# Kernel optimization log

Hardware: AMD Instinct MI355X
Metric: run time of the kernel (lower is better)

Reference implementation:

```python
import math
import jax, jax.numpy as jnp
from jax import lax

D_MODEL = 1024
BATCH = 4
SEQ = 8192
DEPTH = 2

GRID_W = 64
CTX_LEN = 256
N_BRANCH = 4
BRANCH_WIDTH = 256
POOL_WIDTH = 256
POOL_GROUPS = 4
POOL_GROUP_DIM = POOL_WIDTH // POOL_GROUPS
POOL_WINDOWS = (2, 4, 8, 16)
NA_HEADS = 4
NA_HEAD_DIM = 64
NA_WIDTH = NA_HEADS * NA_HEAD_DIM
NA_ROWS = 8
NA_COLS = 16
DIFF_HEADS = 4
DIFF_HEAD_DIM = 32
DIFF_QK_WIDTH = DIFF_HEADS * 2 * DIFF_HEAD_DIM
DIFF_V_WIDTH = DIFF_HEADS * 2 * DIFF_HEAD_DIM
MLA_HEADS = 4
MLA_NOPE_DIM = 64
MLA_ROPE_DIM = 32
MLA_V_DIM = 64
MLA_Q_RANK = 256
MLA_KV_RANK = 128
FFN_HIDDEN = 2816
N_ADA = 9
ROPE_BASE = 10000.0
Q_BLOCK = 128
NORM_EPS = 1e-6
NEG_INF = -1e30
MIX_SPLITS = (POOL_WIDTH, NA_WIDTH, NA_WIDTH, NA_WIDTH, DIFF_QK_WIDTH, DIFF_QK_WIDTH, DIFF_V_WIDTH, MLA_Q_RANK, MLA_KV_RANK, MLA_ROPE_DIM, N_BRANCH * D_MODEL)
MIX_IN_WIDTH = sum(MIX_SPLITS)


def rmsnorm(x, g):
    xf = x.astype(jnp.float32)
    y = xf * lax.rsqrt(jnp.mean(xf * xf, axis=-1, keepdims=True) + NORM_EPS)
    return (y * g.astype(jnp.float32)).astype(x.dtype)


def modulate(xn, shift, scale):
    return xn * (1 + scale) + shift


def swiglu(x, w_in, w_out):
    a, b = jnp.split(x @ w_in, 2, axis=-1)
    return (jax.nn.silu(a) * b) @ w_out


def split_heads(t, h):
    b, n, _ = t.shape
    return t.reshape(b, n, h, -1).transpose(0, 2, 1, 3)


def merge_heads(t):
    b, h, n, d = t.shape
    return t.transpose(0, 2, 1, 3).reshape(b, n, h * d)


def split_mix(proj):
    points, acc = [], 0
    for w in MIX_SPLITS[:-1]:
        acc += w
        points.append(acc)
    return jnp.split(proj, points, axis=-1)


def rope_tables(n, rot_dim):
    t = jnp.arange(n, dtype=jnp.int32)
    pos = jnp.stack([t // GRID_W, t % GRID_W], axis=0).astype(jnp.float32)
    half = rot_dim // 2
    inv = ROPE_BASE ** (-jnp.arange(0, half, 2, dtype=jnp.float32) / half)
    ang = pos[:, :, None] * inv
    return jnp.cos(ang), jnp.sin(ang)


def apply_axial_rope(x, cos, sin):
    half = x.shape[-1] // 2
    quarter = half // 2
    outs = []
    for a in range(2):
        xa = x[..., a * half:(a + 1) * half].astype(jnp.float32)
        x1, x2 = xa[..., :quarter], xa[..., quarter:]
        outs.append(x1 * cos[a] - x2 * sin[a])
        outs.append(x1 * sin[a] + x2 * cos[a])
    return jnp.concatenate(outs, axis=-1).astype(x.dtype)


def sweep_query_blocks(fn, q, axis):
    n = q.shape[axis]
    nb = n // Q_BLOCK
    qb = q.reshape(q.shape[:axis] + (nb, Q_BLOCK) + q.shape[axis + 1:])
    qb = jnp.moveaxis(qb, axis, 0)
    out = lax.map(fn, qb)
    out = jnp.moveaxis(out, 0, 2)
    return out.reshape(out.shape[:2] + (n, out.shape[-1]))


def softmax_attend(q, k, v, scale):
    s = jnp.einsum('bhqd,bhkd->bhqk', q, k).astype(jnp.float32) * scale
    p = jax.nn.softmax(s, axis=-1).astype(v.dtype)
    return jnp.einsum('bhqk,bhkd->bhqd', p, v)


def centred_mean_minus_self(u, w):
    n = u.shape[1]
    cs = jnp.cumsum(u.astype(jnp.float32), axis=1)
    cs = jnp.pad(cs, ((0, 0), (1, 0), (0, 0)))
    i = jnp.arange(n)
    lo = jnp.clip(i - w // 2, 0, n)
    hi = jnp.clip(i - w // 2 + w, 0, n)
    cnt = (hi - lo).astype(jnp.float32)
    mean = (cs[:, hi] - cs[:, lo]) / cnt[None, :, None]
    return mean.astype(u.dtype) - u


def pool_mixer(u, w_grp, scale):
    b, n, _ = u.shape
    ug = u.reshape(b, n, POOL_GROUPS, POOL_GROUP_DIM)
    pooled = jnp.stack([centred_mean_minus_self(ug[:, :, g], w) for g, w in enumerate(POOL_WINDOWS)], axis=2)
    y = jnp.einsum('bngc,gce->bnge', pooled, w_grp).reshape(b, n, POOL_WIDTH)
    return y * scale


def neighbourhood_attention(q, k, v, kc, vc, rpb):
    b, h, n, dh = q.shape
    rows = n // GRID_W
    kr = min(NA_ROWS, rows)
    scale = dh ** -0.5
    r = jnp.arange(rows)
    key_rows = jnp.clip(r - kr // 2, 0, rows - kr)[:, None] + jnp.arange(kr)[None, :]
    j = jnp.arange(GRID_W)
    col_start = jnp.clip(j - NA_COLS // 2, 0, GRID_W - NA_COLS)
    col_ok = (j[None, :] >= col_start[:, None]) & (j[None, :] < col_start[:, None] + NA_COLS)
    dr = key_rows - r[:, None]
    dc = jnp.clip(j[None, :] - j[:, None] + NA_COLS - 1, 0, 2 * NA_COLS - 2)
    bias = jnp.take(rpb[:, dr + NA_ROWS - 1], dc, axis=-1).astype(jnp.float32)
    bias = jnp.where(col_ok, bias, NEG_INF).transpose(0, 1, 3, 2, 4)
    qg = q.reshape(b, h, rows, GRID_W, dh)
    kg = k.reshape(b, h, rows, GRID_W, dh)[:, :, key_rows]
    vg = v.reshape(b, h, rows, GRID_W, dh)[:, :, key_rows]
    s_loc = jnp.einsum('bhrqd,bhrikd->bhrqik', qg, kg).astype(jnp.float32) * scale + bias[None]
    s_ctx = jnp.einsum('bhrqd,bhld->bhrql', qg, kc).astype(jnp.float32) * scale
    n_loc = kr * GRID_W
    s = jnp.concatenate([s_loc.reshape(b, h, rows, GRID_W, n_loc), s_ctx], axis=-1)
    p = jax.nn.softmax(s, axis=-1).astype(v.dtype)
    p_loc = p[..., :n_loc].reshape(b, h, rows, GRID_W, kr, GRID_W)
    out = jnp.einsum('bhrqik,bhrikd->bhrqd', p_loc, vg) + jnp.einsum('bhrql,bhld->bhrqd', p[..., n_loc:], vc)
    return out.reshape(b, h, n, dh)


def diff_heads(t):
    b, n, _ = t.shape
    return t.reshape(b, n, DIFF_HEADS, 2, DIFF_HEAD_DIM).transpose(0, 2, 3, 1, 4)


def diff_attend(q, k, v, lam):
    s = jnp.einsum('bhcqd,bhckd->bhcqk', q, k).astype(jnp.float32) * DIFF_HEAD_DIM ** -0.5
    p = jax.nn.softmax(s, axis=-1)
    w = (p[:, :, 0] - lam * p[:, :, 1]).astype(v.dtype)
    return jnp.einsum('bhqk,bhke->bhqe', w, v)


def mla_project(qa, kva, kr, lp, rope):
    q = split_heads(rmsnorm(qa, lp['mla_q_norm_g']) @ lp['mla_w_qb'], MLA_HEADS)
    kv = split_heads(rmsnorm(kva, lp['mla_kv_norm_g']) @ lp['mla_w_kvb'], MLA_HEADS)
    q_nope, q_rope = q[..., :MLA_NOPE_DIM], q[..., MLA_NOPE_DIM:]
    k_nope, v = kv[..., :MLA_NOPE_DIM], kv[..., MLA_NOPE_DIM:]
    kr = kr[:, None]
    if rope is not None:
        q_rope = apply_axial_rope(q_rope, *rope)
        kr = apply_axial_rope(kr, *rope)
    q = jnp.concatenate([q_nope, q_rope], axis=-1)
    k = jnp.concatenate([k_nope, jnp.broadcast_to(kr, k_nope.shape[:-1] + (MLA_ROPE_DIM,))], axis=-1)
    return q, k, v


def merge_branches(ys, gate, w_branch, w_out):
    b, n, _ = gate.shape
    g = jax.nn.sigmoid(gate).reshape(b, n, N_BRANCH, D_MODEL)
    merged = g[:, :, 0] * (ys[0] @ w_branch[0])
    for i in range(1, N_BRANCH):
        merged = merged + g[:, :, i] * (ys[i] @ w_branch[i])
    return merged @ w_out


def token_mixing(u, uc, lp, lam_init, rope_diff, rope_mla, ctx_out):
    (a_pool, a_nq, a_nk, a_nv, a_dq, a_dk, a_dv, a_mq, a_mkv, a_mkr, a_gate) = split_mix(u @ lp['mix_w_in'])
    (c_pool, c_nq, c_nk, c_nv, c_dq, c_dk, c_dv, c_mq, c_mkv, c_mkr, c_gate) = split_mix(uc @ lp['mix_w_in'])
    y_pool = pool_mixer(a_pool, lp['pool_w'], lp['pool_scale'])
    nk_c, nv_c = split_heads(c_nk, NA_HEADS), split_heads(c_nv, NA_HEADS)
    y_na = merge_heads(neighbourhood_attention(split_heads(a_nq, NA_HEADS), split_heads(a_nk, NA_HEADS), split_heads(a_nv, NA_HEADS), nk_c, nv_c, lp['na_rpb']))
    dl = lp['diff_lambda'].astype(jnp.float32)
    lam = jnp.exp(jnp.sum(dl[0] * dl[1])) - jnp.exp(jnp.sum(dl[2] * dl[3])) + lam_init
    dq = apply_axial_rope(diff_heads(a_dq), *rope_diff)
    dk = apply_axial_rope(diff_heads(a_dk), *rope_diff)
    dv = split_heads(a_dv, DIFF_HEADS)
    dq_c, dk_c, dv_c = diff_heads(c_dq), diff_heads(c_dk), split_heads(c_dv, DIFF_HEADS)
    dk_all = jnp.concatenate([dk, dk_c], axis=3)
    dv_all = jnp.concatenate([dv, dv_c], axis=2)
    d_out = sweep_query_blocks(lambda qb: diff_attend(qb, dk_all, dv_all, lam), dq, axis=3)
    def diff_post(o):
        return merge_heads(rmsnorm(o, lp['diff_subln_g']) * (1.0 - lam_init))
    y_diff = diff_post(d_out)
    mla_scale = (MLA_NOPE_DIM + MLA_ROPE_DIM) ** -0.5
    mq, mk, mv = mla_project(a_mq, a_mkv, a_mkr, lp, rope_mla)
    mq_c, mk_c, mv_c = mla_project(c_mq, c_mkv, c_mkr, lp, None)
    mk_all = jnp.concatenate([mk, mk_c], axis=2)
    mv_all = jnp.concatenate([mv, mv_c], axis=2)
    y_mla = merge_heads(sweep_query_blocks(lambda qb: softmax_attend(qb, mk_all, mv_all, mla_scale), mq, axis=2))
    y = merge_branches([y_pool, y_na, y_diff, y_mla], a_gate, lp['branch_w_out'], lp['mix_w_out'])
    if not ctx_out:
        return y, None
    yc_pool = pool_mixer(c_pool, lp['pool_w'], lp['pool_scale'])
    yc_na = merge_heads(softmax_attend(split_heads(c_nq, NA_HEADS), nk_c, nv_c, NA_HEAD_DIM ** -0.5))
    yc_diff = diff_post(diff_attend(dq_c, dk_c, dv_c, lam))
    yc_mla = merge_heads(softmax_attend(mq_c, mk_c, mv_c, mla_scale))
    yc = merge_branches([yc_pool, yc_na, yc_diff, yc_mla], c_gate, lp['branch_w_out'], lp['mix_w_out'])
    return y, yc


def trunk_layer(h, hc, ada_lat, ada_ctx, lp, lam_init, rope_diff, rope_mla, ctx_out):
    m = jnp.split(ada_lat[:, None, :], N_ADA, axis=-1)
    mc = jnp.split(ada_ctx[None, :], N_ADA, axis=-1)

    def ffn_update(t, mod, sub, ffn_idx):
        tn = modulate(rmsnorm(t, lp['norm_g'][sub]), mod[3 * sub], mod[3 * sub + 1])
        return t + 0.5 * mod[3 * sub + 2] * swiglu(tn, lp['ffn_w_in'][ffn_idx], lp['ffn_w_out'][ffn_idx])

    h = ffn_update(h, m, 0, 0)
    hc = ffn_update(hc, mc, 0, 0)
    u = modulate(rmsnorm(h, lp['norm_g'][1]), m[3], m[4])
    uc = modulate(rmsnorm(hc, lp['norm_g'][1]), mc[3], mc[4])
    y, yc = token_mixing(u, uc, lp, lam_init, rope_diff, rope_mla, ctx_out)
    h = h + m[5] * y
    h = ffn_update(h, m, 2, 1)
    if ctx_out:
        hc = hc + mc[5] * yc
        hc = ffn_update(hc, mc, 2, 1)
    return h, hc


def setup_inputs(seed: int = 0) -> dict:
    key = jax.random.key(seed)
# ... rest of the reference not shown
```

## Files before the change

### kernel.hip

```cpp
#include <hip/hip_runtime.h>
#include <hip/hip_cooperative_groups.h>
#include <cstdio>
namespace cg = cooperative_groups;

#define LAS __attribute__((address_space(3)))
typedef unsigned short bf16_t;
typedef short bf16x8 __attribute__((ext_vector_type(8)));
typedef short s16x4 __attribute__((ext_vector_type(4)));
typedef float f32x4 __attribute__((ext_vector_type(4)));
typedef float f32x16 __attribute__((ext_vector_type(16)));
typedef unsigned u32x4 __attribute__((ext_vector_type(4)));
typedef unsigned u32x2 __attribute__((ext_vector_type(2)));

#ifndef PROBE_Q
#define PROBE_Q (-1)
#endif
#ifndef N_LAUNCH_MODE
#define N_LAUNCH_MODE 1
#endif

constexpr int RL = 32768, RA = 33792, FH = 2816;
constexpr int PJW = 2304;
constexpr int C_NQ = 256, C_NK = 512, C_NV = 768, C_DQ = 1024, C_DK = 1280, C_DV = 1536, C_MQ = 1792, C_MKV = 2048, C_MKR = 2176;
constexpr float LOG2E = 1.4426950408889634f;
// ... 337 lines not shown
    static constexpr bool HOOK = false;
    static constexpr bool PERM = true;
    bf16_t *MQ, *MK, *MV; const float* RSTD; const float2* RT;
    __device__ __forceinline__ void operator()(const f32x4 (&acc)[2][2][4][2], const Unit& u, int wr, int wc, int fr, int fq) const {
        { const int t_ = opaque_tid(); wr = t_ >> 8; wc = (t_ >> 6) & 3; fr = t_ & 15; fq = (t_ >> 4) & 3; }
        const int row0 = u.pm * 256 + wr * 64 + fr;
#pragma unroll
        for (int bj = 0; bj < 2; ++bj) {
            const int cg0 = u.pn * 256 + bj * 128 + wc * 32;
            if (cg0 >= 896) continue;
#pragma unroll
            for (int ai = 0; ai < 2; ++ai)
#pragma unroll
                for (int m = 0; m < 4; ++m) {
                    __builtin_amdgcn_sched_barrier(0);
                    const int row = row0 + ai * 128 + m * 16;
                    float v[8];
                    if (cg0 < 384) {
                        const float rs = RSTD[row * 2];
#pragma unroll
                        for (int n = 0; n < 2; ++n)
#pragma unroll
                            for (int j = 0; j < 4; ++j) v[4 * n + j] = acc[ai][bj][m][n][j] * rs;
                        const int d0 = cg0 % 96;
                        if (d0 == 64) {
                            const bool lat = row < RL; const int t = row & 8191; const int pos = (fq >> 1) ? (t & 63) : (t >> 6); const bool isx2 = fq & 1;
#pragma unroll
                            for (int e = 0; e < 8; ++e) {
                                const float pr = shflx(v[e], 16);
                                const float2 cs = RT[pos * 8 + e];
                                const float r = isx2 ? (pr * cs.y + v[e] * cs.x) : (v[e] * cs.x - pr * cs.y);
                                v[e] = lat ? r : v[e];
                            }
                        }
                        u32x4 w; w.x = cvt_pk_bf16(v[0], v[1]); w.y = cvt_pk_bf16(v[2], v[3]); w.z = cvt_pk_bf16(v[4], v[5]); w.w = cvt_pk_bf16(v[6], v[7]);
                        *(u32x4*)(MQ + (size_t)row * 384 + cg0 + 8 * fq) = w;
                    } else {
                        const float rs = RSTD[row * 2 + 1];
#pragma unroll
                        for (int n = 0; n < 2; ++n)
#pragma unroll
                            for (int j = 0; j < 4; ++j) v[4 * n + j] = acc[ai][bj][m][n][j] * rs;
                        const int cp = cg0 - 384, hd = cp >> 7, d0 = cp & 127;
                        u32x4 w; w.x = cvt_pk_bf16(v[0], v[1]); w.y = cvt_pk_bf16(v[2], v[3]); w.z = cvt_pk_bf16(v[4], v[5]); w.w = cvt_pk_bf16(v[6], v[7]);
                        if (d0 < 64) *(u32x4*)(MK + (size_t)row * 384 + hd * 96 + d0 + 8 * fq) = w;
                        else *(u32x4*)(MV + (size_t)row * 256 + hd * 64 + (d0 - 64) + 8 * fq) = w;
                    }
                }
        }
    }
};
struct EpiMerge {
    static constexpr bool PERM = true, HOOK = true;
    const unsigned char* G8; bf16_t* MG;
    __device__ __forceinline__ void hook(f32x4 (&acc)[2][2][4][2], const Unit& u, int nb, int wr, int wc, int fr, int fq) const {
        { const int t_ = opaque_tid(); wr = t_ >> 8; wc = (t_ >> 6) & 3; fr = t_ & 15; fq = (t_ >> 4) & 3; }
        const int row0 = u.pm * 256 + wr * 64 + fr, c0 = u.pn * 256 + wc * 32 + 8 * fq;
#pragma unroll
        for (int ai = 0; ai < 2; ++ai) {
            u32x2 ga[4][2], gb[4][2];
#pragma unroll
            for (int m = 0; m < 4; ++m)
#pragma unroll
                for (int bj = 0; bj < 2; ++bj) { const int row = row0 + ai * 128 + m * 16, c = c0 + bj * 128;
                    ga[m][bj] = *(const u32x2*)(G8 + g8_off(row, (nb - 1) * 1024 + c)); gb[m][bj] = *(const u32x2*)(G8 + g8_off(row, nb * 1024 + c)); }
#pragma unroll
            for (int m = 0; m < 4; ++m)
#pragma unroll
                for (int bj = 0; bj < 2; ++bj)
#pragma unroll
                    for (int e = 0; e < 8; ++e) { const unsigned qa = ((e < 4 ? ga[m][bj].x : ga[m][bj].y) >> (8 * (e & 3))) & 255u, qb = ((e < 4 ? gb[m][bj].x : gb[m][bj].y) >> (8 * (e & 3))) & 255u;
                        acc[ai][bj][m][e >> 2][e & 3] *= ((float)qa + 0.5f) * fast_rcp((float)qb + 0.5f); }
            __builtin_amdgcn_sched_barrier(0);
        }
    }
    __device__ __forceinline__ void operator()(const f32x4 (&acc)[2][2][4][2], const Unit& u, int wr, int wc, int fr, int fq) const {
        { const int t_ = opaque_tid(); wr = t_ >> 8; wc = (t_ >> 6) & 3; fr = t_ & 15; fq = (t_ >> 4) & 3; }
        const int row0 = u.pm * 256 + wr * 64 + fr, c0 = u.pn * 256 + wc * 32 + 8 * fq;
#pragma unroll
        for (int ai = 0; ai < 2; ++ai) {
            u32x2 gq[4][2];
#pragma unroll
            for (int m = 0; m < 4; ++m)
#pragma unroll
                for (int bj = 0; bj < 2; ++bj) gq[m][bj] = *(const u32x2*)(G8 + g8_off(row0 + ai * 128 + m * 16, 3 * 1024 + c0 + bj * 128));
#pragma unroll
            for (int m = 0; m < 4; ++m)
#pragma unroll
                for (int bj = 0; bj < 2; ++bj) {
                    const int row = row0 + ai * 128 + m * 16, c = c0 + bj * 128;
                    float v[8];
#pragma unroll
                    for (int e = 0; e < 8; ++e) { const unsigned q = ((e < 4 ? gq[m][bj].x : gq[m][bj].y) >> (8 * (e & 3))) & 255u; v[e] = ((float)q + 0.5f) * (1.0f / 256.0f) * acc[ai][bj][m][e >> 2][e & 3]; }
                    u32x4 w; w.x = cvt_pk_bf16(v[0], v[1]); w.y = cvt_pk_bf16(v[2], v[3]); w.z = cvt_pk_bf16(v[4], v[5]); w.w = cvt_pk_bf16(v[6], v[7]);
                    *(u32x4*)(MG + (size_t)row * 1024 + c) = w;
                }
            __builtin_amdgcn_sched_barrier(0);
        }
    }
};

template <class F>
__device__ __forceinline__ void wt_rows64(bf16_t* dst, int K, F srcval, int ldd, int kbeg, int kend) {
    if (ldd == 0) ldd = K;
    if (kend > K) kend = K;
    const int tid_ = opaque_tid(); const int nl = tid_ & 63, kq = tid_ >> 6;
    for (int k0 = kbeg + kq * 8; k0 < kend; k0 += 64) {
        float v[8];
#pragma unroll
        for (int j = 0; j < 8; ++j) v[j] = srcval(nl, k0 + j);
        u32x4 w; w.x = cvt_pk_bf16(v[0], v[1]); w.y = cvt_pk_bf16(v[2], v[3]); w.z = cvt_pk_bf16(v[4], v[5]); w.w = cvt_pk_bf16(v[6], v[7]);
        *(u32x4*)(dst + (size_t)nl * ldd + k0) = w;
    }
}

__device__ void layer_prep_phase(PK p, int l, LAS unsigned char* lds) {
    unsigned char* ws = p->ws;
    const int nW = 1648, nItems = nW + (l == 0 ? 288 + 1 : 0);
    for (int it2 = opaque_bid(); it2 < nItems; it2 += opaque_gdim()) {
        int it, kbeg = 0, kend = 1 << 30;
        if (it2 < 704) { it = it2 >> 2; kbeg = (it2 & 3) * 256; kend = kbeg + 256; }
        else if (it2 < 1056) { const int q = it2 - 704; it = 176 + q / 11; kbeg = (q % 11) * 256; kend = kbeg + 256; }
        else if (it2 < 1456) { const int q = it2 - 1056; it = 208 + (q >> 2); kbeg = (q & 3) * 256; kend = kbeg + 256; }
        else if (it2 < 1520) { const int q = it2 - 1456; it = 308 + (q >> 2); kbeg = (q & 3) * 256; kend = kbeg + 256; }
        else if (it2 < 1568) { it = 324 + (it2 - 1520); }
        else if (it2 < 1632) { const int q = it2 - 1568; it = 372 + (q >> 2); kbeg = (q & 3) * 64; kend = kbeg + 64; }
        else if (it2 < 1648) { it = 388 + (it2 - 1632); }
        else it = 404 + (it2 - 1648);
        if (it < 176) {
            const int f = it / 88, j = it % 88; const float* src = p->ffn_w_in + ((size_t)(l * 2 + f) * 1024) * 5632;
            bf16_t* dst = (bf16_t*)(ws + OFF_W1) + ((size_t)f * 5632 + j * 64) * 1024;
            wt_rows64(dst, 1024, [&](int nl, int k) { const int np = j * 64 + nl, pn = np >> 8, wi = np & 255; const int col = wi < 128 ? pn * 128 + wi : FH + pn * 128 + (wi - 128); return src[(size_t)k * 5632 + col]; }, 0, kbeg, kend);
        } else if (it < 208) {
            const int q = it - 176, f = q / 16, j = q % 16; const float* src = p->ffn_w_out + ((size_t)(l * 2 + f) * FH) * 1024;
            bf16_t* dst = (bf16_t*)(ws + OFF_W2) + ((size_t)f * 1024 + j * 64) * FH;
            wt_rows64(dst, FH, [&](int nl, int k) { return src[(size_t)k * 1024 + j * 64 + nl]; }, 0, kbeg, kend);
        } else if (it < 308) {
            const int j = it - 208; const float* src = p->mix_w_in + (size_t)l * 1024 * 6304;
            bf16_t* dst = (bf16_t*)(ws + OFF_WM) + (size_t)j * 64 * 1024;
            wt_rows64(dst, 1024, [&](int nl, int k) { const int np = j * 64 + nl; const int col = np < 2208 ? np : (np < 2304 ? -1 : np - 96); return col < 0 ? 0.f : src[(size_t)k * 6304 + col]; }, 0, kbeg, kend);
        } else if (it < 324) {
            const int j = it - 308; const float* src = p->mix_w_out + (size_t)l * 1024 * 1024;
            bf16_t* dst = (bf16_t*)(ws + OFF_WO) + (size_t)j * 64 * 1024;
            wt_rows64(dst, 1024, [&](int nl, int k) { return src[(size_t)k * 1024 + j * 64 + nl]; }, 0, kbeg, kend);
        } else if (it < 372) {
            const int q = it - 324, bi = 1 + q / 16, j = q % 16; const float* src = p->branch_w_out + ((size_t)(l * 4 + bi) * 256) * 1024;
            bf16_t* dst = (bf16_t*)(ws + OFF_WB) + (size_t)j * 64 * 1024 + bi * 256;
            wt_rows64(dst, 256, [&](int nl, int k) { return src[(size_t)k * 1024 + j * 64 + nl]; }, 1024, kbeg, kend);
        } else if (it < 388) {
            const int j = it - 372; const float* wb = p->branch_w_out + ((size_t)(l * 4) * 256) * 1024; const float* pw = p->pool_w + (size_t)l * 4 * 64 * 64; const float* ps = p->pool_scale + l * 256;
            bf16_t* dst = (bf16_t*)(ws + OFF_WB) + (size_t)j * 64 * 1024;
            wt_rows64(dst, 256, [&](int nl, int k) { const int gI = k >> 6, n = j * 64 + nl; const float* pr = pw + (size_t)k * 64; float s = 0.f;
                for (int e = 0; e < 64; ++e) s += pr[e] * ps[gI * 64 + e] * wb[(size_t)(gI * 64 + e) * 1024 + n]; return s; }, 1024, kbeg, kend);
        } else if (it < 404) {
            const int j = it - 388; const float* wq = p->mla_w_qb + (size_t)l * 256 * 384; const float* wk = p->mla_w_kvb + (size_t)l * 128 * 512;
            const float* gq = p->mla_q_norm_g + l * 256; const float* gk = p->mla_kv_norm_g + l * 128;
            bf16_t* dst = (bf16_t*)(ws + OFF_WL) + (size_t)j * 64 * 384;
            wt_rows64(dst, 384, [&](int nl, int k) { const int n = j * 64 + nl;
                if (n < 384) return k < 256 ? gq[k] * wq[(size_t)k * 384 + n] : 0.f;
                if (n < 896) return k >= 256 ? gk[k - 256] * wk[(size_t)(k - 256) * 512 + (n - 384)] : 0.f;
                return 0.f; }, 0, kbeg, kend);
        } else if (it < 404 + 288) {
            const int q = it - 404, ll = q / 144, cb = q % 144;
            LAS float* sc = (LAS float*)lds;
            LAS float* red = (LAS float*)(lds + 5 * 1024 * 4);
            __syncthreads();
            for (int i = opaque_tid(); i < 5 * 1024; i += 512) { const int r = i >> 10, k = i & 1023; const float cv = r < 4 ? p->c[r * 1024 + k] : p->c_ctx[k]; sc[i] = cv * sigmoidf_(cv); }
            __syncthreads();
            const int jl = opaque_tid() & 63, kg = opaque_tid() >> 6; const int col = cb * 64 + jl;
            const float* wsrc = p->ada_w + (size_t)ll * 1024 * 9216 + col;
            float a0 = 0.f, a1 = 0.f, a2 = 0.f, a3 = 0.f, a4 = 0.f;
            for (int k = kg * 128; k < kg * 128 + 128; ++k) { const float wv = wsrc[(size_t)k * 9216]; a0 += sc[k] * wv; a1 += sc[1024 + k] * wv; a2 += sc[2048 + k] * wv; a3 += sc[3072 + k] * wv; a4 += sc[4096 + k] * wv; }
            red[(kg * 5 + 0) * 64 + jl] = a0; red[(kg * 5 + 1) * 64 + jl] = a1; red[(kg * 5 + 2) * 64 + jl] = a2; red[(kg * 5 + 3) * 64 + jl] = a3; red[(kg * 5 + 4) * 64 + jl] = a4;
            __syncthreads();
            if (opaque_tid() < 320) { const int r = opaque_tid() >> 6; float s = p->ada_b[ll * 9216 + col];
                for (int q2 = 0; q2 < 8; ++q2) s += red[(q2 * 5 + r) * 64 + jl];
                ((float*)(ws + OFF_MOD))[(size_t)(ll * 5 + r) * 9216 + col] = s; }
        } else {
            for (int i = opaque_tid(); i < 1024; i += 512) { const int pos = i >> 3, fi = i & 7; const float inv = exp2f(-(float)fi * 0.125f * 13.287712379549449f); const float ang = (float)pos * inv;
                ((float2*)(ws + OFF_ROPE))[i] = make_float2(cosf(ang), sinf(ang)); }
        }
    }
}

__device__ void norm_mod_phase(const float* srcL, const float* srcC, float* cpyL, float* cpyC, const float* g, const float* mod, bf16_t* TN, int nrows, const float* pb, int nsl) {
    const int tid_ = opaque_tid(); const int lane = tid_ & 63, gw = opaque_bid() * 8 + (tid_ >> 6), nw = opaque_gdim() * 8;
    for (int row = gw; row < nrows; row += nw) {
        const bool lat = row < RL;
        const float* sp = lat ? srcL + (size_t)row * 1024 : srcC + (size_t)(row - RL) * 1024;
        const float* mp = mod + (lat ? (row >> 13) : 4) * 9216;
        f32x4 v[4]; float ss = 0.f;
#pragma unroll
        for (int j = 0; j < 4; ++j) v[j] = *(const f32x4*)(sp + 256 * j + 4 * lane);
        if (!lat && nsl > 0) {
            for (int sl = 0; sl < nsl; ++sl) { const float* pp = pb + ((size_t)sl * 1024 + (row - RL)) * 1024;
#pragma unroll
                for (int j = 0; j < 4; ++j) v[j] += *(const f32x4*)(pp + 256 * j + 4 * lane); }
            float* wp = (float*)sp;
#pragma unroll
            for (int j = 0; j < 4; ++j) *(f32x4*)(wp + 256 * j + 4 * lane) = v[j];
        }
#pragma unroll
        for (int j = 0; j < 4; ++j) ss += v[j][0] * v[j][0] + v[j][1] * v[j][1] + v[j][2] * v[j][2] + v[j][3] * v[j][3];
        if (cpyL) { float* cp = lat ? cpyL + (size_t)row * 1024 : cpyC + (size_t)(row - RL) * 1024;
#pragma unroll
            for (int j = 0; j < 4; ++j) *(f32x4*)(cp + 256 * j + 4 * lane) = v[j]; }
        ss = wave_sum(ss);
        const float rstd = rsqrtf(ss * (1.0f / 1024.0f) + NEPS);
#pragma unroll
        for (int j = 0; j < 4; ++j) {
            const int col = 256 * j + 4 * lane;
            const f32x4 gg = *(const f32x4*)(g + col), sh = *(const f32x4*)(mp + col), sc = *(const f32x4*)(mp + 1024 + col);
            float o[4];
#pragma unroll
            for (int e = 0; e < 4; ++e) o[e] = (v[j][e] * rstd * gg[e]) * (1.0f + sc[e]) + sh[e];
            u32x2 w; w.x = cvt_pk_bf16(o[0], o[1]); w.y = cvt_pk_bf16(o[2], o[3]);
            *(u32x2*)(TN + (size_t)row * 1024 + col) = w;
        }
    }
}
__device__ void final_norm_phase(float* H, const float* g) {
    const int tid_ = opaque_tid(); const int lane = tid_ & 63, gw = opaque_bid() * 8 + (tid_ >> 6), nw = opaque_gdim() * 8;
    for (int row = gw; row < RL; row += nw) {
        float* sp = H + (size_t)row * 1024; f32x4 v[4]; float ss = 0.f;
#pragma unroll
        for (int j = 0; j < 4; ++j) { v[j] = *(const f32x4*)(sp + 256 * j + 4 * lane); ss += v[j][0] * v[j][0] + v[j][1] * v[j][1] + v[j][2] * v[j][2] + v[j][3] * v[j][3]; }
        ss = wave_sum(ss);
        const float rstd = rsqrtf(ss * (1.0f / 1024.0f) + NEPS);
#pragma unroll
        for (int j = 0; j < 4; ++j) { const f32x4 gg = *(const f32x4*)(g + 256 * j + 4 * lane); *(f32x4*)(sp + 256 * j + 4 * lane) = v[j] * rstd * gg; }
    }
}

__device__ void prep_phase(PK p) {
    unsigned char* ws = p->ws;
    bf16_t* PJ = (bf16_t*)(ws + OFF_B); bf16_t* YB = (bf16_t*)(ws + OFF_A); bf16_t* MK = (bf16_t*)(ws + OFF_MK); float* RSTD = (float*)(ws + OFF_RSTD);
    const float2* RT = (const float2*)(ws + OFF_ROPE);
    const int tid_ = opaque_tid(); const int lane = tid_ & 63, gw = opaque_bid() * 8 + (tid_ >> 6), nw = opaque_gdim() * 8;
    for (int row = gw; row < RA; row += nw) {
        const bool lat = row < RL;
        int t, n; if (lat) { t = row & 8191; n = 8192; } else { t = (row - RL) & 255; n = 256; }
        const int sbase = row - t;
        bf16_t* prow = PJ + (size_t)row * PJW;
        {
            const int wdw = 2 << (lane >> 4), hw = wdw >> 1; const int lo = max(t - hw, 0), hi = min(t + hw, n);
            float s0 = 0.f, s1 = 0.f, s2 = 0.f, s3 = 0.f;
#pragma unroll
            for (int i = 0; i < 16; ++i) {
                const int off = i - 8, tt = t + off; const bool ok = (off >= -hw) && (off < hw) && (tt >= 0) && (tt < n);
                const u32x2 v = *(const u32x2*)(PJ + (size_t)(sbase + (ok ? tt : t)) * PJW + 4 * lane); const float wg = ok ? 1.0f : 0.0f;
                s0 += wg * bf_lo(v.x); s1 += wg * bf_hi(v.x); s2 += wg * bf_lo(v.y); s3 += wg * bf_hi(v.y); }
            const float ic = 1.0f / (float)(hi - lo); const u32x2 sv = *(const u32x2*)(prow + 4 * lane);
            u32x2 w; w.x = cvt_pk_bf16(s0 * ic - bf_lo(sv.x), s1 * ic - bf_hi(sv.x)); w.y = cvt_pk_bf16(s2 * ic - bf_lo(sv.y), s3 * ic - bf_hi(sv.y));
            *(u32x2*)(YB + (size_t)row * 1024 + 4 * lane) = w;
        }
        {
            const u32x2 q = *(const u32x2*)(prow + C_MQ + 4 * lane); const unsigned kv = *(const unsigned*)(prow + C_MKV + 2 * lane);
            float sq = bf_lo(q.x) * bf_lo(q.x) + bf_hi(q.x) * bf_hi(q.x) + bf_lo(q.y) * bf_lo(q.y) + bf_hi(q.y) * bf_hi(q.y);
            float sk = bf_lo(kv) * bf_lo(kv) + bf_hi(kv) * bf_hi(kv);
            sq = wave_sum(sq); sk = wave_sum(sk);
            if (lane == 0) { RSTD[row * 2] = rsqrtf(sq * (1.0f / 256.0f) + NEPS); RSTD[row * 2 + 1] = rsqrtf(sk * (1.0f / 128.0f) + NEPS); }
        }
        if (lane < 34) {
            const bool iskr = lane >= 32; const int a = lane & 1;
            bf16_t* ep = iskr ? prow + C_MKR + a * 16 : prow + ((lane >> 4) ? C_DK : C_DQ) + ((lane >> 1) & 7) * 32 + a * 16;
            const u32x4 e0 = *(const u32x4*)ep, e1 = *(const u32x4*)(ep + 8);
            float x1[8], x2[8];
            x1[0] = bf_lo(e0.x); x1[1] = bf_hi(e0.x); x1[2] = bf_lo(e0.y); x1[3] = bf_hi(e0.y); x1[4] = bf_lo(e0.z); x1[5] = bf_hi(e0.z); x1[6] = bf_lo(e0.w); x1[7] = bf_hi(e0.w);
            x2[0] = bf_lo(e1.x); x2[1] = bf_hi(e1.x); x2[2] = bf_lo(e1.y); x2[3] = bf_hi(e1.y); x2[4] = bf_lo(e1.z); x2[5] = bf_hi(e1.z); x2[6] = bf_lo(e1.w); x2[7] = bf_hi(e1.w);
            if (lat) { const int pos = a ? (t & 63) : (t >> 6);
#pragma unroll
                for (int i = 0; i < 8; ++i) { const float2 cs = RT[pos * 8 + i]; const float o1 = x1[i] * cs.x - x2[i] * cs.y, o2 = x1[i] * cs.y + x2[i] * cs.x; x1[i] = o1; x2[i] = o2; } }
            u32x4 w0, w1; w0.x = cvt_pk_bf16(x1[0], x1[1]); w0.y = cvt_pk_bf16(x1[2], x1[3]); w0.z = cvt_pk_bf16(x1[4], x1[5]); w0.w = cvt_pk_bf16(x1[6], x1[7]);
            w1.x = cvt_pk_bf16(x2[0], x2[1]); w1.y = cvt_pk_bf16(x2[2], x2[3]); w1.z = cvt_pk_bf16(x2[4], x2[5]); w1.w = cvt_pk_bf16(x2[6], x2[7]);
            if (iskr) {
#pragma unroll
                for (int hh = 0; hh < 4; ++hh) { bf16_t* kp = MK + (size_t)row * 384 + hh * 96 + 64 + a * 16; *(u32x4*)kp = w0; *(u32x4*)(kp + 8) = w1; }
            } else if (lat) { *(u32x4*)ep = w0; *(u32x4*)(ep + 8) = w1; }
        }
    }
}

#define MFMA32(a, b, c) __builtin_amdgcn_mfma_f32_32x32x16_bf16((a), (b), (c), 0, 0, 0)
typedef float f32x2 __attribute__((ext_vector_type(2)));
template <int MODE>
__device__ __forceinline__ void attn_item(PK p, int l, LAS unsigned char* lds, int b, int h, int qb, bool ctxq, float lam, float lam_init) {
    constexpr int NCOMP = (MODE == 1) ? 2 : 1, NKS = (MODE == 0) ? 4 : ((MODE == 1) ? 2 : 6), KW = NCOMP * NKS * 16, KCH = KW / 8, KSTR = KW * 2 + 16, VSTR = 192;
    constexpr int KBUF = 64 * KSTR, VBUF = 64 * VSTR, BUFSZ = KBUF + VBUF, BIAS_OFF = 3 * BUFSZ;
    constexpr bool STAG = (MODE != 0);
    const int tid = opaque_tid(), w = tid >> 6, lane = tid & 63, g = lane >> 5, l32 = lane & 31;
    unsigned char* ws = p->ws;
    const bf16_t* PJ = (const bf16_t*)(ws + OFF_B);
    const bf16_t *Qp, *Kp, *Vp; int ldq, ldk, ldv, outoff; float scale;
    if (MODE == 0) { Qp = PJ + C_NQ + 64 * h; Kp = PJ + C_NK + 64 * h; Vp = PJ + C_NV + 64 * h; ldq = ldk = ldv = PJW; outoff = 256 + 64 * h; scale = 0.125f; }
    else if (MODE == 1) { Qp = PJ + C_DQ + 64 * h; Kp = PJ + C_DK + 64 * h; Vp = PJ + C_DV + 64 * h; ldq = ldk = ldv = PJW; outoff = 512 + 64 * h; scale = 0.17677669529663687f; }
    else { Qp = (const bf16_t*)(ws + OFF_D) + 96 * h; Kp = (const bf16_t*)(ws + OFF_MK) + 96 * h; Vp = (const bf16_t*)(ws + OFF_MV) + 64 * h; ldq = ldk = 384; ldv = 256; outoff = 768 + 64 * h; scale = 0.10206207261596575f; }
    const float cs = scale * LOG2E;
    int qrow0, loc0, nloc;
    if (ctxq) { qrow0 = RL + b * 256; loc0 = 0; nloc = 0; }
    else { qrow0 = b * 8192 + qb * 256;
        if (MODE == 0) { const int r0 = qb * 4; loc0 = clampi(r0 - 4, 0, 120); nloc = clampi(r0 - 1, 0, 120) + 8 - loc0; } else { loc0 = 0; nloc = 128; } }
    const int nt = nloc + 4;
    const bool nabias = (MODE == 0) && !ctxq;
    const bool late = STAG && (w >= 4);
    const int rw = qb * 4 + (w >> 1), sw = clampi(rw - 4, 0, 120);
    const int jq = 32 * (w & 1) + l32, cst = clampi(jq - 8, 0, 48);
    if (nabias && tid < 465) ((LAS float*)(lds + BIAS_OFF))[tid] = p->na_rpb[(size_t)(l * 4 + h) * 465 + tid] * LOG2E;

    const size_t qrow = (size_t)qrow0 + 32 * w + l32;
    bf16x8 qf[NCOMP * NKS];
#pragma unroll
    for (int i = 0; i < NCOMP * NKS; ++i) {
        const u32x4 raw = *(const u32x4*)(Qp + qrow * ldq + 16 * i + 8 * g);
        u32x4 sc4; sc4.x = cvt_pk_bf16(bf_lo(raw.x) * cs, bf_hi(raw.x) * cs); sc4.y = cvt_pk_bf16(bf_lo(raw.y) * cs, bf_hi(raw.y) * cs);
        sc4.z = cvt_pk_bf16(bf_lo(raw.z) * cs, bf_hi(raw.z) * cs); sc4.w = cvt_pk_bf16(bf_lo(raw.w) * cs, bf_hi(raw.w) * cs);
        qf[i] = __builtin_bit_cast(bf16x8, sc4);
    }

    const int kr0 = tid / KCH, kc0 = tid % KCH, kr1 = (tid + 512) / KCH, kc1 = (tid + 512) % KCH, vr = tid >> 3, vc = tid & 7;
    const bool hask1 = (KCH == 12) && (tid < 256);
    u32x4 rk0, rk1 = (u32x4){0u, 0u, 0u, 0u}, rv;
#define TILE_ROW(t) ((t) < nloc ? (b * 8192 + 64 * (loc0 + (t))) : (RL + b * 256 + 64 * ((t) - nloc)))
#define LOAD_TILE(t) do { const size_t _tb = (size_t)TILE_ROW(t); rk0 = *(const u32x4*)(Kp + (_tb + kr0) * ldk + kc0 * 8); \
        if (hask1) rk1 = *(const u32x4*)(Kp + (_tb + kr1) * ldk + kc1 * 8); rv = *(const u32x4*)(Vp + (_tb + vr) * ldv + vc * 8); } while (0)
#define STORE_TILE(buf) do { LAS unsigned char* _kb = lds + (buf) * BUFSZ; *(LAS u32x4*)(_kb + kr0 * KSTR + kc0 * 16) = rk0; \
        if (hask1) *(LAS u32x4*)(_kb + kr1 * KSTR + kc1 * 16) = rk1; *(LAS u32x4*)(_kb + KBUF + vr * VSTR + vc * 16) = rv; } while (0)

    float mrun[NCOMP], lsum[NCOMP]; f32x16 O[NCOMP][2];
#pragma unroll
    for (int c = 0; c < NCOMP; ++c) { mrun[c] = -1e30f; lsum[c] = 0.f;
#pragma unroll
        for (int dt = 0; dt < 2; ++dt)
#pragma unroll
            for (int r = 0; r < 16; ++r) O[c][dt][r] = 0.f; }
    bf16x8 P[NCOMP][2][2];
#pragma unroll
    for (int c = 0; c < NCOMP; ++c)
#pragma unroll
        for (int kt = 0; kt < 2; ++kt)
#pragma unroll
            for (int s2 = 0; s2 < 2; ++s2) P[c][kt][s2] = (bf16x8){0, 0, 0, 0, 0, 0, 0, 0};

    LOAD_TILE(0); STORE_TILE(0); __syncthreads();
    const int koff = l32 * KSTR + g * 16;
    const int i16 = lane & 15, tq = i16 >> 2, tp = i16 & 3, blk = (lane >> 4) & 1;
    const int voff = (4 * g + tq) * VSTR + (16 * blk + 4 * tp) * 2;
#define PV_TILE(buf) do { LAS unsigned char* _vb = lds + (buf) * BUFSZ + KBUF + voff; \
        _Pragma("unroll") for (int kt = 0; kt < 2; ++kt) { bf16x8 vf[2][2]; \
            _Pragma("unroll") for (int s2 = 0; s2 < 2; ++s2) _Pragma("unroll") for (int dt = 0; dt < 2; ++dt) { LAS unsigned char* vp = _vb + (32 * kt + 16 * s2) * VSTR + dt * 64; \
                const s16x4 lo = __builtin_amdgcn_ds_read_tr16_b64_v4i16((LAS s16x4*)vp); const s16x4 hi = __builtin_amdgcn_ds_read_tr16_b64_v4i16((LAS s16x4*)(vp + 8 * VSTR)); \
                vf[s2][dt] = __builtin_shufflevector(lo, hi, 0, 1, 2, 3, 4, 5, 6, 7); } \
            __builtin_amdgcn_s_setprio(1); \
            _Pragma("unroll") for (int s2 = 0; s2 < 2; ++s2) _Pragma("unroll") for (int dt = 0; dt < 2; ++dt) _Pragma("unroll") for (int c = 0; c < NCOMP; ++c) O[c][dt] = MFMA32(vf[s2][dt], P[c][kt][s2], O[c][dt]); \
            __builtin_amdgcn_s_setprio(0); } } while (0)

#define PV_TILE_C(buf, cc) do { LAS unsigned char* _vb = lds + (buf) * BUFSZ + KBUF + voff; \
        _Pragma("unroll") for (int kt = 0; kt < 2; ++kt) { bf16x8 vf[2][2]; \
            _Pragma("unroll") for (int s2 = 0; s2 < 2; ++s2) _Pragma("unroll") for (int dt = 0; dt < 2; ++dt) { LAS unsigned char* vp = _vb + (32 * kt + 16 * s2) * VSTR + dt * 64; \
                const s16x4 lo = __builtin_amdgcn_ds_read_tr16_b64_v4i16((LAS s16x4*)vp); const s16x4 hi = __builtin_amdgcn_ds_read_tr16_b64_v4i16((LAS s16x4*)(vp + 8 * VSTR)); \
                vf[s2][dt] = __builtin_shufflevector(lo, hi, 0, 1, 2, 3, 4, 5, 6, 7); } \
            __builtin_amdgcn_s_setprio(1); \
            _Pragma("unroll") for (int s2 = 0; s2 < 2; ++s2) _Pragma("unroll") for (int dt = 0; dt < 2; ++dt) O[cc][dt] = MFMA32(vf[s2][dt], P[cc][kt][s2], O[cc][dt]); \
            __builtin_amdgcn_s_setprio(0); } } while (0)
    bool pend = false, zref = false; int pbuf = 0, cbuf = 0;
    for (int t = 0; t < nt; ++t) {
        const bool more = (t + 1 < nt);
        if (more) LOAD_TILE(t + 1);
        bool active = true; int krow = 0;
        if (nabias && t < nloc) { krow = loc0 + t; active = (krow >= sw) && (krow < sw + 8); }
        bool slow = (MODE == 0) || (t == 0);
        if (active) {
          again:
            LAS unsigned char* Kb = lds + cbuf * BUFSZ + koff;
            f32x16 S[NCOMP][2];
#pragma unroll
            for (int c = 0; c < NCOMP; ++c)
#pragma unroll
                for (int kt = 0; kt < 2; ++kt) {
                    bf16x8 kf[NKS];
#pragma unroll
                    for (int ks = 0; ks < NKS; ++ks) kf[ks] = *(const LAS bf16x8*)(Kb + kt * 32 * KSTR + (c * NKS + ks) * 32);
#pragma unroll
                    for (int r = 0; r < 16; ++r) S[c][kt][r] = 0.f;
                    __builtin_amdgcn_s_setprio(1);
#pragma unroll
                    for (int ks = 0; ks < NKS; ++ks) S[c][kt] = MFMA32(kf[ks], qf[c * NKS + ks], S[c][kt]);
                    __builtin_amdgcn_s_setprio(0);
                }
            if (STAG && late && pend) { PV_TILE(pbuf); pend = false; }
            float mxc[NCOMP], mnw[NCOMP];
            if (!slow) {
#pragma unroll
                for (int c = 0; c < NCOMP; ++c) mnw[c] = mrun[c];
            } else {
#pragma unroll
            for (int c = 0; c < NCOMP; ++c) {
                float mx = -1e30f;
                if (nabias && t < nloc) {
                    const LAS float* bt = (const LAS float*)(lds + BIAS_OFF) + (krow - rw + 7) * 31;
#pragma unroll
                    for (int kt = 0; kt < 2; ++kt)
#pragma unroll
                        for (int r = 0; r < 16; ++r) { const int jk = 32 * kt + (r & 3) + 8 * (r >> 2) + 4 * g; const bool ok = (jk >= cst) && (jk < cst + 16);
                            const float bv = bt[clampi(jk - jq + 15, 0, 30)]; const float xv = ok ? (S[c][kt][r] + bv) : -1e30f; S[c][kt][r] = xv; mx = fmaxf(mx, xv); }
                } else {
#pragma unroll
                    for (int kt = 0; kt < 2; ++kt)
#pragma unroll
                        for (int r = 0; r < 16; r += 2) mx = fmaxf(fmaxf(mx, S[c][kt][r]), S[c][kt][r + 1]);
                }
                mxc[c] = mx;
            }
#pragma unroll
            for (int c = 0; c < NCOMP; ++c) mxc[c] = fmaxf(mxc[c], shflx(mxc[c], 32));
            bool grow = false;
#pragma unroll
            for (int c = 0; c < NCOMP; ++c) { mnw[c] = fmaxf(mrun[c], mxc[c]); grow = grow || (mnw[c] > mrun[c]); }
            if (MODE != 0) {
                bool big = false;
#pragma unroll
                for (int c = 0; c < NCOMP; ++c) big = big || !(fabsf(mnw[c]) < 40.0f);
                zref = (t == 0) && !__any(big);
                if (zref) {
#pragma unroll
                    for (int c = 0; c < NCOMP; ++c) mnw[c] = 0.0f; }
            }
            if (__any(grow)) {
#pragma unroll
                for (int c = 0; c < NCOMP; ++c) { const float alpha = fast_exp2(mrun[c] - mnw[c]); lsum[c] *= alpha;
#pragma unroll
                    for (int dt = 0; dt < 2; ++dt) O[c][dt] *= alpha;
                    mrun[c] = mnw[c]; }
            }
            }
            if (!zref) {
#pragma unroll
            for (int c = 0; c < NCOMP; ++c) { const f32x2 m2 = (f32x2){mnw[c], mnw[c]};
#pragma unroll
                for (int kt = 0; kt < 2; ++kt)
#pragma unroll
                    for (int r = 0; r < 16; r += 2) { const f32x2 d = (f32x2){S[c][kt][r], S[c][kt][r + 1]} - m2; S[c][kt][r] = d.x; S[c][kt][r + 1] = d.y; } }
            }
#pragma unroll
            for (int c = 0; c < NCOMP; ++c)
#pragma unroll
                for (int kt = 0; kt < 2; ++kt)
#pragma unroll
                    for (int r = 0; r < 16; ++r) S[c][kt][r] = fast_exp2(S[c][kt][r]);
#pragma unroll
            for (int c = 0; c < NCOMP; ++c) { f32x2 rs2 = (f32x2){0.f, 0.f};
#pragma unroll
                for (int kt = 0; kt < 2; ++kt)
#pragma unroll
                    for (int s2 = 0; s2 < 2; ++s2) { u32x4 pk;
#pragma unroll
                        for (int e = 0; e < 4; ++e) { const f32x2 ev = (f32x2){S[c][kt][8 * s2 + 2 * e], S[c][kt][8 * s2 + 2 * e + 1]}; rs2 += ev; pk[e] = cvt_pk_bf16(ev.x, ev.y); }
                        P[c][kt][s2] = __builtin_bit_cast(bf16x8, pk); }
                mxc[c] = rs2.x + rs2.y; }
            if (!slow) { bool bad = false;
#pragma unroll
                for (int c = 0; c < NCOMP; ++c) bad = bad || !(mxc[c] < 1.0e18f);
                if (__any(bad)) { slow = true; goto again; } }
#pragma unroll
            for (int c = 0; c < NCOMP; ++c) lsum[c] += mxc[c];
            if (!(STAG && late)) PV_TILE(cbuf);
            if (STAG && late) { pend = true; pbuf = cbuf; }
        }
        const int nbuf = (cbuf == 2) ? 0 : cbuf + 1;
        if (more) STORE_TILE(nbuf);
        __syncthreads();
        cbuf = nbuf;
    }
    if (STAG && late && pend) PV_TILE(pbuf);
#undef PV_TILE
#undef PV_TILE_C
#undef TILE_ROW
#undef LOAD_TILE
#undef STORE_TILE
    float inv[NCOMP];
#pragma unroll
    for (int c = 0; c < NCOMP; ++c) { const float lt = lsum[c] + shflx(lsum[c], 32); inv[c] = 1.0f / lt; }
    bf16_t* op = (bf16_t*)(ws + OFF_A) + qrow * 1024 + outoff;
    if (MODE == 1) {
        const float li1 = lam * inv[NCOMP - 1]; float ss = 0.f;
#pragma unroll
        for (int dt = 0; dt < 2; ++dt)
#pragma unroll
            for (int r = 0; r < 16; ++r) { const float o = O[0][dt][r] * inv[0] - li1 * O[NCOMP - 1][dt][r]; O[0][dt][r] = o; ss += o * o; }
        ss += shflx(ss, 32);
        const float rstd = rsqrtf(ss * (1.0f / 64.0f) + NEPS) * (1.0f - lam_init);
        const float* sg = p->diff_subln_g + l * 64;
#pragma unroll
        for (int dt = 0; dt < 2; ++dt)
#pragma unroll
            for (int rq = 0; rq < 4; ++rq) { const int dv = 32 * dt + 8 * rq + 4 * g; const f32x4 gg = *(const f32x4*)(sg + dv);
                u32x2 wv; wv.x = cvt_pk_bf16(O[0][dt][4 * rq] * rstd * gg[0], O[0][dt][4 * rq + 1] * rstd * gg[1]); wv.y = cvt_pk_bf16(O[0][dt][4 * rq + 2] * rstd * gg[2], O[0][dt][4 * rq + 3] * rstd * gg[3]);
                *(u32x2*)(op + dv) = wv; }
    } else {
#pragma unroll
        for (int dt = 0; dt < 2; ++dt)
#pragma unroll
            for (int rq = 0; rq < 4; ++rq) { const int dv = 32 * dt + 8 * rq + 4 * g;
                u32x2 wv; wv.x = cvt_pk_bf16(O[0][dt][4 * rq] * inv[0], O[0][dt][4 * rq + 1] * inv[0]); wv.y = cvt_pk_bf16(O[0][dt][4 * rq + 2] * inv[0], O[0][dt][4 * rq + 3] * inv[0]);
                *(u32x2*)(op + dv) = wv; }
    }
    __syncthreads();
}

__device__ void attn_phase(PK p, int l, LAS unsigned char* lds) {
    const float lam_init = (l == 0) ? 0.2f : 0.35550906759502f;
    const float* dl = p->diff_lambda + l * 128;
    float d01 = 0.f, d23 = 0.f;
    for (int i = 0; i < 32; ++i) { d01 += dl[i] * dl[32 + i]; d23 += dl[64 + i] * dl[96 + i]; }
    const float lam = expf(d01) - expf(d23) + lam_init;
    const int nItems = 1536 + (l == 0 ? 48 : 0);
    for (int it = opaque_bid(); it < nItems; it += opaque_gdim()) {
        if (it < 1536) {
            const int ty = it >> 9, idx = it & 511, bh = ((idx & 7) << 1) | (idx >> 8), b = bh >> 2, h = bh & 3, qb = (idx >> 3) & 31;
            if (ty == 0) attn_item<1>(p, l, lds, b, h, qb, false, lam, lam_init);
            else if (ty == 1) attn_item<2>(p, l, lds, b, h, qb, false, lam, lam_init);
            else attn_item<0>(p, l, lds, b, h, qb, false, lam, lam_init);
        } else {
            const int idx = it - 1536, ty = idx >> 4, b = (idx >> 2) & 3, h = idx & 3;
            if (ty == 0) attn_item<1>(p, l, lds, b, h, 0, true, lam, lam_init);
            else if (ty == 1) attn_item<2>(p, l, lds, b, h, 0, true, lam, lam_init);
            else attn_item<0>(p, l, lds, b, h, 0, true, lam, lam_init);
        }
    }
}

constexpr int PH_PER_LAYER = 14, N_PHASES = 2 * PH_PER_LAYER + 1;

__device__ __forceinline__ void run_phase(PK p, int ph, LAS unsigned char* lds, float rcoef) {
    unsigned char* ws = p->ws;
    pg8::StaticOrder S;
    if (ph == N_PHASES - 1) { final_norm_phase(p->out, p->final_norm_g); return; }
    int l = ph / PH_PER_LAYER; const int q = ph % PH_PER_LAYER;
#define OPQL asm volatile("" : "+s"(l))
#define HC ((float*)(ws + OFF_HC))
#define MOD ((const float*)(ws + OFF_MOD) + (size_t)l * 5 * 9216)
#define TN ((bf16_t*)(ws + OFF_A))
#define HID ((bf16_t*)(ws + OFF_B))
#define Mlate ((l == 0) ? RA : RL)
    switch (q) {
    case 0: OPQL; layer_prep_phase(p, l, lds); break;
    case 1: OPQL; if (l == 0) norm_mod_phase(p->x, p->ctx, p->out, HC, p->norm_g + (l * 3 + 0) * 1024, MOD, TN, RA, nullptr, 0);
            else norm_mod_phase(p->out, HC, nullptr, nullptr, p->norm_g + (l * 3 + 0) * 1024, MOD, TN, RA, (const float*)(ws + OFF_PB), 11); break;
    case 2: case 12: { OPQL; const int f = (q == 2) ? 0 : 1; const int M = (q == 2) ? RA : Mlate;
        pg8::Gemm g{TN, (const bf16_t*)(ws + OFF_W1) + (size_t)f * 5632 * 1024, M, 5632, 1024, 1024, 1024}; S.init(M, 5632, opaque_gdim(), opaque_bid());
        EpiSwiglu E{HID}; pg8::gemm_phase(lds, g, S, E); } break;
    case 4: OPQL; norm_mod_phase(p->out, HC, nullptr, nullptr, p->norm_g + (l * 3 + 1) * 1024, MOD + 3 * 1024, TN, RA, (const float*)(ws + OFF_PB), 11); break;
    case 5: { OPQL; pg8::Gemm g{TN, (const bf16_t*)(ws + OFF_WM), RA, 6400, 1024, 1024, 1024}; S.init(RA, 6400, opaque_gdim(), opaque_bid());
        EpiPJ E{(bf16_t*)(ws + OFF_B), ws + OFF_C}; pg8::gemm_phase(lds, g, S, E); } break;
    case 6: prep_phase(p); break;
    case 7: { OPQL; pg8::Gemm g{(const bf16_t*)(ws + OFF_B) + C_MQ, (const bf16_t*)(ws + OFF_WL), RA, 1024, 384, PJW, 384}; S.init(RA, 1024, opaque_gdim(), opaque_bid());
        EpiMLA E{(bf16_t*)(ws + OFF_D), (bf16_t*)(ws + OFF_MK), (bf16_t*)(ws + OFF_MV), (const float*)(ws + OFF_RSTD), (const float2*)(ws + OFF_ROPE)}; pg8::gemm_phase(lds, g, S, E); } break;
    case 8: OPQL; attn_phase(p, l, lds); break;
    case 9: { OPQL; pg8::Gemm g{(const bf16_t*)(ws + OFF_A), (const bf16_t*)(ws + OFF_WB), Mlate, 1024, 1024, 1024, 1024}; S.init(Mlate, 1024, opaque_gdim(), opaque_bid());
        EpiMerge E{ws + OFF_C, (bf16_t*)(ws + OFF_D)}; pg8::gemm_phase(lds, g, S, E); } break;
    case 3: case 13: case 10: { OPQL;
        const bool isout = (q == 10); const int f = (q == 13) ? 1 : 0;
        const bf16_t* A = isout ? (const bf16_t*)(ws + OFF_D) : (const bf16_t*)HID;
        const bf16_t* Bt = isout ? (const bf16_t*)(ws + OFF_WO) : (const bf16_t*)(ws + OFF_W2) + (size_t)f * 1024 * FH;
        const int K = isout ? 1024 : FH;
        const float* gate = MOD + (isout ? 5 : (q == 3 ? 2 : 8)) * 1024;
        const float coef = (isout ? 1.0f : 0.5f) * rcoef;
        const bool withctx = (q == 3) || (l == 0);
        { pg8::Gemm g{A, Bt, RL, 1024, K, K, K}; S.init(RL, 1024, opaque_gdim(), opaque_bid());
          EpiResid E{p->out, HC, gate, coef}; pg8::gemm_phase(lds, g, S, E); }
        if (withctx) {
            const int nsu = 16 * (K / 256);
            for (int su = opaque_bid(); su < nsu; su += opaque_gdim()) {
                const int ks = su >> 4, pmn = su & 15;
                pg8::SingleUnit SU; SU.pm = 128 + (pmn >> 2); SU.pn = pmn & 3; SU.has = true;
                pg8::Gemm g2{A + ks * 256, Bt + ks * 256, RA, 1024, 256, K, K};
                EpiPartial E2{(float*)(ws + OFF_PB) + (size_t)ks * 1024 * 1024, gate + 4 * 9216, coef}; pg8::gemm_phase(lds, g2, SU, E2);
            }
        }
    } break;
    case 11: OPQL; norm_mod_phase(p->out, HC, nullptr, nullptr, p->norm_g + (l * 3 + 2) * 1024, MOD + 6 * 1024, TN, Mlate, (const float*)(ws + OFF_PB), 4); break;
    }
#undef OPQL
#undef HC
#undef MOD
#undef TN
#undef HID
#undef Mlate
}

__global__ void __launch_bounds__(512, 2) fwd_megakernel(Params p) {
    extern __shared__ __attribute__((aligned(16))) unsigned char shm[];
    LAS unsigned char* lds = (LAS unsigned char*)shm;
#if N_LAUNCH_MODE == 1
    cg::grid_group grid = cg::this_grid();
    const int ph_lo = p.ph_lo, ph_hi = p.ph_hi;
    volatile LAS unsigned* st = (volatile LAS unsigned*)(lds + pg8::STAGE_BYTES);
    unsigned* bar = (unsigned*)(p.ws + OFF_BAR);
    if (opaque_tid() < 4) st[opaque_tid()] = 0u;
    if (opaque_bid() == 0) for (int i = opaque_tid(); i < XCD_BAR_WORDS; i += 512) bar[i] = 0u;
    __syncthreads();
#if PROBE_Q >= 0
    const int nseq = 2 * (PH_PER_LAYER + 1) + 1;
    for (int i = 0; i < nseq; ++i) {
        int ph;
        if (i == nseq - 1) ph = N_PHASES - 1;
        else { const int li = i / (PH_PER_LAYER + 1), r = i % (PH_PER_LAYER + 1); ph = li * PH_PER_LAYER + (r <= PROBE_Q ? r : r - 1); }
        PK pk = (PK)__builtin_amdgcn_kernarg_segment_ptr();
        asm volatile("" : "+s"(pk));
        run_phase(pk, ph, lds, 1.0f);
        if (i == 0) { grid.sync(); xcd_barrier_post(bar); }
        else if (i + 1 < nseq) xcd_barrier(bar, st);
    }
#else
    for (int ph = ph_lo; ph < ph_hi; ++ph) {
        PK pk = (PK)__builtin_amdgcn_kernarg_segment_ptr();
        asm volatile("" : "+s"(pk));
        run_phase(pk, ph, lds, 1.0f);
        if (ph == ph_lo) { grid.sync(); xcd_barrier_post(bar); }
        else if (ph + 1 < ph_hi) xcd_barrier(bar, st);
    }
#endif
#else
    const int ph_lo = p.ph_lo, ph_hi = p.ph_hi;
    for (int ph = ph_lo; ph < ph_hi; ++ph) { PK pk = (PK)__builtin_amdgcn_kernarg_segment_ptr(); asm volatile("" : "+s"(pk)); run_phase(pk, ph, lds, 1.0f); }
#endif
}

extern "C" void kernel_launch(void* const* d_in, const int* in_sizes, int n_in, void* d_out, int out_size, void* d_ws, size_t ws_size, hipStream_t stream) {
    constexpr int LDS_BYTES = pg8::STAGE_BYTES + 16;
    static int grid_blocks = 0;
    if (grid_blocks == 0) {
        if (n_in != 22 || ws_size < WS_END) { fprintf(stderr, "kernel_launch: unexpected inputs (n_in %d, ws %zu < %zu)\n", n_in, ws_size, (size_t)WS_END); grid_blocks = -1; return; }
        int dev = 0, cus = 0, per_cu = 0;
        hipGetDevice(&dev); hipDeviceGetAttribute(&cus, hipDeviceAttributeMultiprocessorCount, dev);
        if (hipFuncSetAttribute((const void*)fwd_megakernel, hipFuncAttributeMaxDynamicSharedMemorySize, LDS_BYTES) != hipSuccess) { fprintf(stderr, "hipFuncSetAttribute failed\n"); grid_blocks = -1; return; }
        if (hipOccupancyMaxActiveBlocksPerMultiprocessor(&per_cu, (const void*)fwd_megakernel, 512, LDS_BYTES) != hipSuccess || per_cu < 1) per_cu = 1;
        (void)hipGetLastError();
        grid_blocks = cus * 1;
    }
    if (grid_blocks < 0) return;
    Params hp{};
    const float** pp = (const float**)&hp;
    for (int i = 0; i < 22; ++i) pp[i] = (const float*)d_in[i];
    hp.out = (float*)d_out; hp.ws = (unsigned char*)d_ws;
#if N_LAUNCH_MODE == 1
    hp.ph_lo = 0; hp.ph_hi = N_PHASES;
    void* args[] = {&hp};
    hipError_t e = hipLaunchCooperativeKernel((const void*)fwd_megakernel, dim3(grid_blocks), dim3(512), args, LDS_BYTES, stream);
    if (e != hipSuccess) fprintf(stderr, "cooperative launch failed: %s (grid %d)\n", hipGetErrorString(e), grid_blocks);
#else
    for (int ph = 0; ph < N_PHASES; ++ph) { hp.ph_lo = ph; hp.ph_hi = ph + 1; hipLaunchKernelGGL(fwd_megakernel, dim3(grid_blocks), dim3(512), LDS_BYTES, stream, hp); }
#endif
}
```

Baseline: 6.832 ms.

## Software-pipeline MLA attention by deferring P·V of the previous tile

```diff
diff --git a/kernel.hip b/kernel.hip
--- a/kernel.hip
+++ b/kernel.hip
@@ -663,7 +663,8 @@
         if (MODE == 0) { const int r0 = qb * 4; loc0 = clampi(r0 - 4, 0, 120); nloc = clampi(r0 - 1, 0, 120) + 8 - loc0; } else { loc0 = 0; nloc = 128; } }
     const int nt = nloc + 4;
     const bool nabias = (MODE == 0) && !ctxq;
-    const bool late = STAG && (w >= 4);
+    constexpr bool PIPE = (MODE == 2);
+    const bool late = STAG && !PIPE && (w >= 4);
     const int rw = qb * 4 + (w >> 1), sw = clampi(rw - 4, 0, 120);
     const int jq = 32 * (w & 1) + l32, cst = clampi(jq - 8, 0, 48);
     if (nabias && tid < 465) ((LAS float*)(lds + BIAS_OFF))[tid] = p->na_rpb[(size_t)(l * 4 + h) * 465 + tid] * LOG2E;
@@ -723,6 +724,19 @@
             __builtin_amdgcn_s_setprio(1); \
             _Pragma("unroll") for (int s2 = 0; s2 < 2; ++s2) _Pragma("unroll") for (int dt = 0; dt < 2; ++dt) O[cc][dt] = MFMA32(vf[s2][dt], P[cc][kt][s2], O[cc][dt]); \
             __builtin_amdgcn_s_setprio(0); } } while (0)
+    bf16x8 Pold[NCOMP][2][2];
+#pragma unroll
+    for (int c = 0; c < NCOMP; ++c)
+#pragma unroll
+        for (int kt = 0; kt < 2; ++kt)
+#pragma unroll
+            for (int s2 = 0; s2 < 2; ++s2) Pold[c][kt][s2] = (bf16x8){0, 0, 0, 0, 0, 0, 0, 0};
+#define PV_TILE_OLD(buf) do { LAS unsigned char* _vb = lds + (buf) * BUFSZ + KBUF + voff; \
+        _Pragma("unroll") for (int kt = 0; kt < 2; ++kt) { bf16x8 vf[2][2]; \
+            _Pragma("unroll") for (int s2 = 0; s2 < 2; ++s2) _Pragma("unroll") for (int dt = 0; dt < 2; ++dt) { LAS unsigned char* vp = _vb + (32 * kt + 16 * s2) * VSTR + dt * 64; \
+                const s16x4 lo = __builtin_amdgcn_ds_read_tr16_b64_v4i16((LAS s16x4*)vp); const s16x4 hi = __builtin_amdgcn_ds_read_tr16_b64_v4i16((LAS s16x4*)(vp + 8 * VSTR)); \
+                vf[s2][dt] = __builtin_shufflevector(lo, hi, 0, 1, 2, 3, 4, 5, 6, 7); } \
+            _Pragma("unroll") for (int s2 = 0; s2 < 2; ++s2) _Pragma("unroll") for (int dt = 0; dt < 2; ++dt) _Pragma("unroll") for (int c = 0; c < NCOMP; ++c) O[c][dt] = MFMA32(vf[s2][dt], Pold[c][kt][s2], O[c][dt]); } } while (0)
     bool pend = false, zref = false; int pbuf = 0, cbuf = 0;
     for (int t = 0; t < nt; ++t) {
         const bool more = (t + 1 < nt);
@@ -802,6 +816,7 @@
 #pragma unroll
                     for (int r = 0; r < 16; r += 2) { const f32x2 d = (f32x2){S[c][kt][r], S[c][kt][r + 1]} - m2; S[c][kt][r] = d.x; S[c][kt][r + 1] = d.y; } }
             }
+            if (PIPE) PV_TILE_OLD(pbuf);
 #pragma unroll
             for (int c = 0; c < NCOMP; ++c)
 #pragma unroll
@@ -818,14 +833,37 @@
                         for (int e = 0; e < 4; ++e) { const f32x2 ev = (f32x2){S[c][kt][8 * s2 + 2 * e], S[c][kt][8 * s2 + 2 * e + 1]}; rs2 += ev; pk[e] = cvt_pk_bf16(ev.x, ev.y); }
                         P[c][kt][s2] = __builtin_bit_cast(bf16x8, pk); }
                 mxc[c] = rs2.x + rs2.y; }
+            if (PIPE) {
+                __builtin_amdgcn_sched_group_barrier(0x100, 16, 0);
+#pragma unroll
+                for (int i = 0; i < 8; ++i) { __builtin_amdgcn_sched_group_barrier(0x008, 1, 0); __builtin_amdgcn_sched_group_barrier(0x400, 4, 0); __builtin_amdgcn_sched_group_barrier(0x002, 4, 0); }
+            }
             if (!slow) { bool bad = false;
 #pragma unroll
                 for (int c = 0; c < NCOMP; ++c) bad = bad || !(mxc[c] < 1.0e18f);
-                if (__any(bad)) { slow = true; goto again; } }
+                if (__any(bad)) { slow = true;
+                    if (PIPE) {
+#pragma unroll
+                        for (int c = 0; c < NCOMP; ++c)
+#pragma unroll
+                            for (int kt = 0; kt < 2; ++kt)
+#pragma unroll
+                                for (int s2 = 0; s2 < 2; ++s2) Pold[c][kt][s2] = (bf16x8){0, 0, 0, 0, 0, 0, 0, 0}; }
+                    goto again; } }
 #pragma unroll
             for (int c = 0; c < NCOMP; ++c) lsum[c] += mxc[c];
+            if (PIPE) {
+#pragma unroll
+                for (int c = 0; c < NCOMP; ++c)
+#pragma unroll
+                    for (int kt = 0; kt < 2; ++kt)
+#pragma unroll
+                        for (int s2 = 0; s2 < 2; ++s2) Pold[c][kt][s2] = P[c][kt][s2];
+                pbuf = cbuf;
+            } else {
             if (!(STAG && late)) PV_TILE(cbuf);
             if (STAG && late) { pend = true; pbuf = cbuf; }
+            }
         }
         const int nbuf = (cbuf == 2) ? 0 : cbuf + 1;
         if (more) STORE_TILE(nbuf);
@@ -833,6 +871,8 @@
         cbuf = nbuf;
     }
     if (STAG && late && pend) PV_TILE(pbuf);
+    if (PIPE) PV_TILE_OLD(pbuf);
+#undef PV_TILE_OLD
 #undef PV_TILE
 #undef PV_TILE_C
 #undef TILE_ROW
```

Result: no change. 6.791 ms (-0.6%).
